# Kernel optimization log

Hardware: AMD Instinct MI355X
Metric: run time of the kernel (lower is better)

Reference implementation:

```python
"""Hybrid bidirectional encoder layer: macaron SwiGLU pair around a gated parallel token-mixing sub-layer
(dilated sliding-window attention mixture + FNet Fourier mixing + memory cross-attention), sandwich RMSNorm,
shared T5 relative-position bias table.

Inputs: x_prompt (BATCH, SEQ, D_MODEL), x_sample (DEC_BATCH, DEC_SEQ, D_MODEL),
        mem_prompt (BATCH, MEM_TOKENS, D_MODEL), mem_sample (DEC_BATCH, MEM_TOKENS, D_MODEL), weights.
Outputs: (y_prompt (BATCH, SEQ, D_MODEL), y_sample (DEC_BATCH, DEC_SEQ, D_MODEL)).
"""
import math
import jax, jax.numpy as jnp
from jax import lax

D_MODEL = 2048
BATCH = 16
SEQ = 2048
DEPTH = 1
DEC_BATCH = 4
DEC_SEQ = 4096

DILATED_GROUPS = ((128, 1), (512, 4), (2048, 16))
N_DIL_GROUPS = 3
GROUP_HEADS = 4
ATTN_HEAD_DIM = 128
ATTN_HEADS = N_DIL_GROUPS * GROUP_HEADS
ATTN_WIDTH = ATTN_HEADS * ATTN_HEAD_DIM
ATTN_OUT = GROUP_HEADS * ATTN_HEAD_DIM
FNET_GROUPS = 4
FNET_GROUP_DIM = 256
FNET_WIDTH = FNET_GROUPS * FNET_GROUP_DIM
MEM_TOKENS = 256
MEM_HEADS = 4
MEM_HEAD_DIM = 256
MEM_WIDTH = MEM_HEADS * MEM_HEAD_DIM
IN_WIDTH = 3 * ATTN_WIDTH + FNET_WIDTH + MEM_WIDTH
N_BRANCHES = 3
D_FF = 5632
N_BUCKETS = 32
MAX_EXACT = 8
REL_MAX_DIST = 1024
RMS_EPS = 1e-6
NEG_INF = -1e30


def _rms(x, g):
    xf = x.astype(jnp.float32)
    y = xf * lax.rsqrt(jnp.mean(xf * xf, axis=-1, keepdims=True) + RMS_EPS)
    return (y * g.astype(jnp.float32)).astype(x.dtype)


def _swiglu(h, w_in, w_out):
    a, b = jnp.split(h @ w_in, 2, axis=-1)
    return (jax.nn.silu(a) * b) @ w_out


def _t5_bucket(rel):
    half = N_BUCKETS // 2
    n = jnp.abs(rel)
    nf = jnp.maximum(n, 1).astype(jnp.float32)
    large = MAX_EXACT + (jnp.log(nf / MAX_EXACT) / math.log(REL_MAX_DIST / MAX_EXACT)
                         * (half - MAX_EXACT)).astype(jnp.int32)
    large = jnp.minimum(large, half - 1)
    return jnp.where(rel > 0, half, 0) + jnp.where(n < MAX_EXACT, n, large)


def _dilated_group(q, k, v, window, dil, bias_table):
    B, S, H, E = q.shape
    L = S // dil
    R = window // (2 * dil)
    nblk = -(-L // R)
    Lp = nblk * R

    def sub(t):
        return t.reshape(B, L, dil, H, E).transpose(0, 2, 1, 3, 4)

    qs = jnp.pad(sub(q), ((0, 0), (0, 0), (0, Lp - L), (0, 0), (0, 0))).reshape(B, dil, nblk, R, H, E)

    def key_blocks(t):
        tp = jnp.pad(sub(t), ((0, 0), (0, 0), (R, Lp - L + R), (0, 0), (0, 0)))
        tp = tp.reshape(B, dil, nblk + 2, R, H, E)
        return jnp.concatenate([tp[:, :, :-2], tp[:, :, 1:-1], tp[:, :, 2:]], axis=3)

    kb = key_blocks(k)
    vb = key_blocks(v)
    s_idx = jnp.arange(R)[:, None]
    t_idx = jnp.arange(3 * R)[None, :]
    delta = t_idx - R - s_idx
    bias = bias_table[_t5_bucket(delta * dil)].transpose(2, 0, 1).astype(jnp.float32)
    key_sub = jnp.arange(nblk)[:, None, None] * R - R + t_idx[None]
    valid = (jnp.abs(delta) <= R)[None] & (key_sub >= 0) & (key_sub < L)

    logits = jnp.einsum('bdnqhe,bdnkhe->bdnhqk', qs, kb).astype(jnp.float32) * (E ** -0.5) + bias
    logits = jnp.where(valid[:, None], logits, NEG_INF)
    m = jnp.max(logits, axis=-1, keepdims=True)
    p = jnp.exp(logits - m)
    den = jnp.sum(p, axis=-1, keepdims=True)
    o = jnp.einsum('bdnhqk,bdnkhe->bdnqhe', p / den, vb.astype(jnp.float32))
    lse = (m + jnp.log(den))[..., 0]
    o = o.reshape(B, dil, Lp, H, E)[:, :, :L].transpose(0, 2, 1, 3, 4).reshape(B, S, H, E)
    lse = lse.transpose(0, 1, 2, 4, 3).reshape(B, dil, Lp, H)[:, :, :L].transpose(0, 2, 1, 3).reshape(B, S, H)
    return o, lse


def _dilated_mixture(q, k, v, rel_bias):
    B, S = q.shape[:2]
    outs, lses = [], []
    for g, (window, dil) in enumerate(DILATED_GROUPS):
        o, lse = _dilated_group(q[:, :, g], k[:, :, g], v[:, :, g], window, dil,
                                rel_bias[:, g * GROUP_HEADS:(g + 1) * GROUP_HEADS])
        outs.append(o)
        lses.append(lse)
    alpha = jax.nn.softmax(jnp.stack(lses, axis=0), axis=0)
    o = jnp.sum(alpha[..., None] * jnp.stack(outs, axis=0), axis=0)
    return o.reshape(B, S, ATTN_OUT).astype(q.dtype)


def _fourier(u):
    B, S, _ = u.shape
    ug = u.reshape(B, S, FNET_GROUPS, FNET_GROUP_DIM).astype(jnp.float32)
    f = jnp.fft.fft2(ug, axes=(1, 3), norm="ortho").real
    return f.reshape(B, S, FNET_WIDTH).astype(u.dtype)


def _memory(q_m, mem, mem_norm, w_mem_kv):
    B, S, _ = q_m.shape
    M = mem.shape[1]
    kv = (_rms(mem, mem_norm) @ w_mem_kv).reshape(B, M, 2, MEM_HEADS, MEM_HEAD_DIM)
    q = q_m.reshape(B, S, MEM_HEADS, MEM_HEAD_DIM)
    logits = jnp.einsum('bshe,bmhe->bhsm', q, kv[:, :, 0]).astype(jnp.float32) * (MEM_HEAD_DIM ** -0.5)
    p = jax.nn.softmax(logits, axis=-1)
    o = jnp.einsum('bhsm,bmhe->bshe', p, kv[:, :, 1].astype(jnp.float32))
    return o.reshape(B, S, MEM_WIDTH).astype(q_m.dtype)


def _layer(x, mem, rel_bias, f1_pre, f1_wi, f1_wo, f1_post, mix_pre, mem_norm, w_in, w_mem_kv,
           w_gate, b_gate, w_pa, w_pf, w_pm, w_out, mix_post, f2_pre, f2_wi, f2_wo, f2_post):
    B, S, D = x.shape
    x = x + 0.5 * _rms(_swiglu(_rms(x, f1_pre), f1_wi, f1_wo), f1_post)
    h = _rms(x, mix_pre)
    z = h @ w_in
    qkv_a = z[..., :3 * ATTN_WIDTH].reshape(B, S, 3, N_DIL_GROUPS, GROUP_HEADS, ATTN_HEAD_DIM)
    u_f = z[..., 3 * ATTN_WIDTH:3 * ATTN_WIDTH + FNET_WIDTH]
    q_m = z[..., 3 * ATTN_WIDTH + FNET_WIDTH:]
    a = _dilated_mixture(qkv_a[:, :, 0], qkv_a[:, :, 1], qkv_a[:, :, 2], rel_bias)
    f = _fourier(u_f)
    m = _memory(q_m, mem, mem_norm, w_mem_kv)
    gates = jax.nn.sigmoid((h @ w_gate + b_gate).astype(jnp.float32)).astype(x.dtype).reshape(B, S, N_BRANCHES, D)
    merged = gates[:, :, 0] * (a @ w_pa) + gates[:, :, 1] * (f @ w_pf) + gates[:, :, 2] * (m @ w_pm)
    x = x + _rms(merged @ w_out, mix_post)
    x = x + 0.5 * _rms(_swiglu(_rms(x, f2_pre), f2_wi, f2_wo), f2_post)
    return x


def setup_inputs(seed: int = 0) -> dict:
    key = jax.random.key(seed)
    ks = jax.random.split(key, 32)
    f32 = jnp.float32

    def w(k, shape, fan_in):
        return jax.random.normal(k, shape, f32) * (fan_in ** -0.5)

    def gain(k):
        return 1.0 + 0.01 * jax.random.normal(k, (DEPTH, D_MODEL), f32)

    return {
        "x_prompt": jax.random.normal(ks[0], (BATCH, SEQ, D_MODEL), f32),
        "x_sample": jax.random.normal(ks[1], (DEC_BATCH, DEC_SEQ, D_MODEL), f32),
        "mem_prompt": jax.random.normal(ks[2], (BATCH, MEM_TOKENS, D_MODEL), f32),
        "mem_sample": jax.random.normal(ks[3], (DEC_BATCH, MEM_TOKENS, D_MODEL), f32),
        "rel_bias": 0.1 * jax.random.normal(ks[4], (N_BUCKETS, ATTN_HEADS), f32),
        "ffn1_norm_pre": gain(ks[5]),
        "ffn1_w_in": w(ks[6], (DEPTH, D_MODEL, 2 * D_FF), D_MODEL),
        "ffn1_w_out": w(ks[7], (DEPTH, D_FF, D_MODEL), D_FF),
        "ffn1_norm_post": gain(ks[8]),
        "mix_norm_pre": gain(ks[9]),
        "mem_norm": gain(ks[10]),
        "w_in": w(ks[11], (DEPTH, D_MODEL, IN_WIDTH), D_MODEL),
        "w_mem_kv": w(ks[12], (DEPTH, D_MODEL, 2 * MEM_WIDTH), D_MODEL),
        "w_gate": w(ks[13], (DEPTH, D_MODEL, N_BRANCHES * D_MODEL), D_MODEL),
        "b_gate": 0.01 * jax.random.normal(ks[14], (DEPTH, N_BRANCHES * D_MODEL), f32),
        "w_proj_attn": w(ks[15], (DEPTH, ATTN_OUT, D_MODEL), ATTN_OUT),
        "w_proj_fnet": w(ks[16], (DEPTH, FNET_WIDTH, D_MODEL), FNET_WIDTH),
        "w_proj_mem": w(ks[17], (DEPTH, MEM_WIDTH, D_MODEL), MEM_WIDTH),
        "w_out": w(ks[18], (DEPTH, D_MODEL, D_MODEL), D_MODEL),
        "mix_norm_post": gain(ks[19]),
        "ffn2_norm_pre": gain(ks[20]),
        "ffn2_w_in": w(ks[21], (DEPTH, D_MODEL, 2 * D_FF), D_MODEL),
        "ffn2_w_out": w(ks[22], (DEPTH, D_FF, D_MODEL), D_FF),
        "ffn2_norm_post": gain(ks[23]),
    }


def reference(x_prompt, x_sample, mem_prompt, mem_sample, rel_bias,
              ffn1_norm_pre, ffn1_w_in, ffn1_w_out, ffn1_norm_post,
              mix_norm_pre, mem_norm, w_in, w_mem_kv, w_gate, b_gate,
              w_proj_attn, w_proj_fnet, w_proj_mem, w_out, mix_norm_post,
              ffn2_norm_pre, ffn2_w_in, ffn2_w_out, ffn2_norm_post):
    y_prompt = x_prompt
    y_sample = x_sample
    for l in range(DEPTH):
        lw = (ffn1_norm_pre[l], ffn1_w_in[l], ffn1_w_out[l], ffn1_norm_post[l],
              mix_norm_pre[l], mem_norm[l], w_in[l], w_mem_kv[l], w_gate[l], b_gate[l],
              w_proj_attn[l], w_proj_fnet[l], w_proj_mem[l], w_out[l], mix_norm_post[l],
              ffn2_norm_pre[l], ffn2_w_in[l], ffn2_w_out[l], ffn2_norm_post[l])
        y_prompt = _layer(y_prompt, mem_prompt, rel_bias, *lw)
        y_sample = _layer(y_sample, mem_sample, rel_bias, *lw)
    return (y_prompt, y_sample)
```

## Files before the change

### kernel.hip

```cpp
#include <hip/hip_runtime.h>
#include <hip/hip_cooperative_groups.h>
#include <cstdio>
#include <cstdint>
namespace cg = cooperative_groups;

#ifndef MK_COOP
#define MK_COOP 1
#endif

#define LAS __attribute__((address_space(3)))
typedef unsigned short bf16_t;
typedef short bf16x8 __attribute__((ext_vector_type(8)));
typedef float f32x4 __attribute__((ext_vector_type(4)));
typedef float f32x16 __attribute__((ext_vector_type(16)));
typedef unsigned u32x4 __attribute__((ext_vector_type(4)));
typedef unsigned u32x2 __attribute__((ext_vector_type(2)));

constexpr int TT = 49152, DM = 2048, DFF = 5632, NIN = 6656, NGT = 6144, CH = 16384, NAFM = 2560;
constexpr int TP = 32768;
constexpr float RMS_EPS = 1e-6f;
constexpr float LOG2E = 1.4426950408889634f;
constexpr size_t MiB = 1u << 20;
constexpr size_t WS_W1U = 1 * MiB;
constexpr size_t WS_W1D = WS_W1U + 44 * MiB;
// ... 199 lines not shown
#undef PG8_LDB
#undef PG8_MMA
#undef PG8_WAIT_V
#undef PG8_WAIT_L
#undef PG8_BAR
#undef PG8_SCHED
}
}

struct SchedStd {
    pg8::StaticOrder so; const char* A; const char* B; bf16_t* C; size_t a_tile, b_tile; int ldc, ccols, nt;
    __device__ __forceinline__ bool next(int i, pg8::Unit& u) const {
        pg8::PN p; if (!so.next(i, p)) return false;
        u.A = A + (size_t)p.pm * a_tile; u.B = B + (size_t)p.pn * b_tile; u.C = C + (size_t)p.pm * 256 * ldc + (size_t)p.pn * ccols; u.C2 = nullptr; u.nt = nt; u.aux = p.pn * 256; return true; }
};
struct SchedF1 {
    const char* D; const char* Z; bf16_t* Yt; int S, nunits, G, c;
    __device__ __forceinline__ bool next(int i, pg8::Unit& u) const {
        const int L = i * G + c; if (L >= nunits) return false;
        const int lg = (S == 4096) ? 4 : 3; const int pn = L & ((1 << lg) - 1); int t = L >> lg; const int pm = t & 1; t >>= 1; const int g = t & 3; const int b = t >> 2;
        u.A = D + (size_t)pm * 256 * 256 * 2; u.B = Z + ((size_t)(b * S + pn * 256) * NIN + 4608 + g * 256) * 2;
        u.C = Yt + (size_t)(b * 1024 + g * 256) * (2 * S) + (size_t)pm * S + pn * 256; u.C2 = nullptr; u.nt = 4; u.aux = 0; return true; }
};
struct SchedF2 {
    const char* DS; const char* Yt; bf16_t* AFM; int S, nunits, G, c;
    __device__ __forceinline__ bool next(int i, pg8::Unit& u) const {
        const int L = i * G + c; if (L >= nunits) return false;
        const int lg = (S == 4096) ? 4 : 3; const int pn = L & 3; const int t = L >> 2; const int pm = t & ((1 << lg) - 1); const int b = t >> lg;
        u.A = DS + (size_t)pm * 256 * (2 * S) * 2; u.B = Yt + (size_t)(b * 1024 + pn * 256) * (2 * S) * 2;
        u.C = AFM + (size_t)(b * S + pm * 256) * NAFM + 512 + pn * 256; u.C2 = nullptr; u.nt = (2 * S) >> 6; u.aux = 0; return true; }
};
struct SchedP {
    pg8::StaticOrder so; const char* AFM; const char* WP; bf16_t* Gc;
    __device__ __forceinline__ bool next(int i, pg8::Unit& u) const {
        const int j = i / 3, b = i - 3 * j; pg8::PN p; if (!so.next(j, p)) return false;
        const int koff = (b == 0) ? 0 : (b == 1 ? 512 : 1536);
        u.A = AFM + ((size_t)p.pm * 256 * NAFM + koff) * 2; u.B = WP + ((size_t)p.pn * 256 * NAFM + koff) * 2;
        u.C = Gc + (size_t)p.pm * 256 * NGT + p.pn * 256; u.C2 = u.C + b * 2048; u.nt = (b == 0) ? 8 : 16; u.aux = b + 4 * (b * 2048 + p.pn * 256); return true; }
};

__device__ __forceinline__ void row_op(const bf16_t* y, const float* xin, float* xout, bf16_t* xn, const float* g_post, const float* g_pre, float cres, int lane) {
    float v[32];
#pragma unroll
    for (int j = 0; j < 4; ++j) { const int e0 = j * 512 + lane * 8; const f32x4 a = *(const f32x4*)(xin + e0), b = *(const f32x4*)(xin + e0 + 4);
#pragma unroll
        for (int e = 0; e < 4; ++e) { v[j * 8 + e] = a[e]; v[j * 8 + 4 + e] = b[e]; } }
    if (y) {
        float yv[32]; float ss = 0.f;
#pragma unroll
        for (int j = 0; j < 4; ++j) { const u32x4 w = *(const u32x4*)(y + j * 512 + lane * 8);
            yv[j * 8 + 0] = bf_lo(w.x); yv[j * 8 + 1] = bf_hi(w.x); yv[j * 8 + 2] = bf_lo(w.y); yv[j * 8 + 3] = bf_hi(w.y);
            yv[j * 8 + 4] = bf_lo(w.z); yv[j * 8 + 5] = bf_hi(w.z); yv[j * 8 + 6] = bf_lo(w.w); yv[j * 8 + 7] = bf_hi(w.w); }
#pragma unroll
        for (int i = 0; i < 32; ++i) ss += yv[i] * yv[i];
        ss = wave_sum(ss);
        const float rs = cres * (1.0f / sqrtf(ss * (1.0f / DM) + RMS_EPS));
#pragma unroll
        for (int j = 0; j < 4; ++j) { const int e0 = j * 512 + lane * 8; const f32x4 a = *(const f32x4*)(g_post + e0), b = *(const f32x4*)(g_post + e0 + 4);
#pragma unroll
            for (int e = 0; e < 4; ++e) { v[j * 8 + e] += yv[j * 8 + e] * rs * a[e]; v[j * 8 + 4 + e] += yv[j * 8 + 4 + e] * rs * b[e]; } }
    }
    if (xout) {
#pragma unroll
        for (int j = 0; j < 4; ++j) { const int e0 = j * 512 + lane * 8;
            *(f32x4*)(xout + e0) = (f32x4){v[j * 8 + 0], v[j * 8 + 1], v[j * 8 + 2], v[j * 8 + 3]};
            *(f32x4*)(xout + e0 + 4) = (f32x4){v[j * 8 + 4], v[j * 8 + 5], v[j * 8 + 6], v[j * 8 + 7]}; }
    }
    if (xn) {
        float ss = 0.f;
#pragma unroll
        for (int i = 0; i < 32; ++i) ss += v[i] * v[i];
        ss = wave_sum(ss);
        const float rs = 1.0f / sqrtf(ss * (1.0f / DM) + RMS_EPS);
#pragma unroll
        for (int j = 0; j < 4; ++j) { const int e0 = j * 512 + lane * 8; const f32x4 a = *(const f32x4*)(g_pre + e0), b = *(const f32x4*)(g_pre + e0 + 4);
            u32x4 w; w.x = cvt_pk_bf16(v[j * 8 + 0] * rs * a[0], v[j * 8 + 1] * rs * a[1]); w.y = cvt_pk_bf16(v[j * 8 + 2] * rs * a[2], v[j * 8 + 3] * rs * a[3]);
            w.z = cvt_pk_bf16(v[j * 8 + 4] * rs * b[0], v[j * 8 + 5] * rs * b[1]); w.w = cvt_pk_bf16(v[j * 8 + 6] * rs * b[2], v[j * 8 + 7] * rs * b[3]);
            *(u32x4*)(xn + e0) = w; }
    }
}

__device__ __forceinline__ void transpose_item(const float* W, int N, bf16_t* WT, int ldk, int koff, int row_off, int k0, int n0, LAS float* scr, int lane) {
#pragma unroll 8
    for (int i = 0; i < 32; ++i) { const int kk = 2 * i + (lane >> 5); scr[kk * 33 + (lane & 31)] = W[(size_t)(k0 + kk) * N + n0 + (lane & 31)]; }
    asm volatile("s_waitcnt lgkmcnt(0)" ::: "memory");
    const int c = lane & 7;
#pragma unroll
    for (int j = 0; j < 4; ++j) { const int n = (lane >> 3) + 8 * j; const LAS float* s = scr + (8 * c) * 33 + n;
        u32x4 o; o.x = cvt_pk_bf16(s[0 * 33], s[1 * 33]); o.y = cvt_pk_bf16(s[2 * 33], s[3 * 33]); o.z = cvt_pk_bf16(s[4 * 33], s[5 * 33]); o.w = cvt_pk_bf16(s[6 * 33], s[7 * 33]);
        *(u32x4*)(WT + (size_t)(row_off + n) * ldk + koff + k0 + 8 * c) = o; }
    asm volatile("s_waitcnt lgkmcnt(0)" ::: "memory");
}
__device__ __forceinline__ void convert_weight(const float* W, int K, int N, bf16_t* WT, int ldk, int koff, bool swiglu_perm, LAS float* scr, int gw, int ngw, int lane) {
    const int nblk = N / 32, nitems = (K / 64) * nblk;
    for (int it = gw; it < nitems; it += ngw) {
        const int kb = it / nblk, nb = it - kb * nblk, n0 = nb * 32;
        int row_off = n0;
        if (swiglu_perm) { const int half = (n0 >= DFF) ? 1 : 0; const int n1 = n0 - half * DFF; row_off = (n1 >> 7) * 256 + half * 128 + (n1 & 127); }
        transpose_item(W, N, WT, ldk, koff, row_off - 0, kb * 64, n0, scr, lane);
    }
}

__device__ __forceinline__ int crow(int r, int hi) { return (r & 3) + 8 * (r >> 2) + 4 * hi; }
__device__ __forceinline__ bf16x8 pack8(const f32x16& s, int b) {
    u32x4 w; w.x = cvt_pk_bf16(s[b + 0], s[b + 1]); w.y = cvt_pk_bf16(s[b + 2], s[b + 3]); w.z = cvt_pk_bf16(s[b + 4], s[b + 5]); w.w = cvt_pk_bf16(s[b + 6], s[b + 7]);
    return __builtin_bit_cast(bf16x8, w);
}
__device__ __forceinline__ void dil_attn_unit(bf16_t* z, float* lse, const LAS float* biasL, int S, int unit, int lane) {
    const int h12 = unit >> 9, w = unit & 511;
    const int g = h12 >> 2, sh = 2 * g, L = S >> sh;
    const int spb = S >> 5; const int b = w / spb, v = w - b * spb; const int nlb = L >> 5; const int r = v / nlb, lb = v - r * nlb; const int l0 = lb * 32;
    const int q = lane & 31, hi = lane >> 5; const int lq = l0 + q;
    const size_t seqbase = (size_t)b * S;
    bf16_t* qrow = z + (seqbase + ((size_t)lq << sh) + r) * NIN + h12 * 128;
    bf16x8 qf[8];
#pragma unroll
    for (int ks = 0; ks < 8; ++ks) qf[ks] = *(const bf16x8*)(qrow + ks * 16 + hi * 8);
    f32x16 o[4];
#pragma unroll
    for (int dt = 0; dt < 4; ++dt)
#pragma unroll
        for (int i = 0; i < 16; ++i) o[dt][i] = 0.f;
    float m = -1e30f, lsum = 0.f;
    const float sc = 0.08838834764831845f * LOG2E;
    const LAS float* bl = biasL + h12 * 132 + 64;
    for (int kt = 0; kt < 5; ++kt) {
        const int kl0 = l0 - 64 + kt * 32;
        if (kl0 + 31 < 0 || kl0 >= L) continue;
        int kl = kl0 + q; kl = kl < 0 ? 0 : (kl > L - 1 ? L - 1 : kl);
        const bf16_t* kp = z + (seqbase + ((size_t)kl << sh) + r) * NIN + 1536 + h12 * 128 + hi * 8;
        f32x16 s;
#pragma unroll
        for (int i = 0; i < 16; ++i) s[i] = 0.f;
#pragma unroll
        for (int ks = 0; ks < 8; ++ks) { const bf16x8 kf = *(const bf16x8*)(kp + ks * 16); s = __builtin_amdgcn_mfma_f32_32x32x16_bf16(kf, qf[ks], s, 0, 0, 0); }
        float mx = -1e30f;
#pragma unroll
        for (int i = 0; i < 16; ++i) { const int lk = kl0 + crow(i, hi); const int dl = lk - lq; const bool valid = (dl >= -64) && (dl <= 64) && (lk >= 0) && (lk < L);
            const int di = dl < -64 ? -64 : (dl > 64 ? 64 : dl);
            const float vv = valid ? (s[i] * sc + bl[di]) : -1e30f; s[i] = vv; mx = fmaxf(mx, vv); }
        mx = fmaxf(mx, __shfl_xor(mx, 32));
        const float mn = fmaxf(m, mx); const float f = __builtin_amdgcn_exp2f(m - mn); m = mn;
        float ps = 0.f;
#pragma unroll
        for (int i = 0; i < 16; ++i) { const float p = __builtin_amdgcn_exp2f(s[i] - mn); s[i] = p; ps += p; }
        lsum = lsum * f + ps;
#pragma unroll
        for (int dt = 0; dt < 4; ++dt)
#pragma unroll
            for (int i = 0; i < 16; ++i) o[dt][i] *= f;
        const bf16x8 pa0 = pack8(s, 0), pa1 = pack8(s, 8);
#pragma unroll
        for (int s_ = 0; s_ < 2; ++s_) {
            const bf16_t* vr[8];
#pragma unroll
            for (int i = 0; i < 8; ++i) { int lk = kl0 + crow(8 * s_ + i, hi); lk = lk < 0 ? 0 : (lk > L - 1 ? L - 1 : lk);
                vr[i] = z + (seqbase + ((size_t)lk << sh) + r) * NIN + 3072 + h12 * 128 + q; }
#pragma unroll
            for (int dt = 0; dt < 4; ++dt) { bf16x8 vf;
#pragma unroll
                for (int i = 0; i < 8; ++i) vf[i] = (short)vr[i][dt * 32];
                o[dt] = __builtin_amdgcn_mfma_f32_32x32x16_bf16(vf, s_ ? pa1 : pa0, o[dt], 0, 0, 0); }
        }
    }
    lsum += __shfl_xor(lsum, 32);
    const float inv = 1.0f / lsum;
#pragma unroll
    for (int dt = 0; dt < 4; ++dt)
#pragma unroll
        for (int rg = 0; rg < 4; ++rg) { u32x2 w2; w2.x = cvt_pk_bf16(o[dt][4 * rg + 0] * inv, o[dt][4 * rg + 1] * inv); w2.y = cvt_pk_bf16(o[dt][4 * rg + 2] * inv, o[dt][4 * rg + 3] * inv);
            *(u32x2*)(qrow + dt * 32 + 8 * rg + 4 * hi) = w2; }
    if (hi == 0) lse[(seqbase + ((size_t)lq << sh) + r) * 12 + h12] = m + log2f(lsum);
}
__device__ __forceinline__ void mem_attn_unit(const bf16_t* z, const bf16_t* KVb, bf16_t* afm, int unit, int lane) {
    const int h = unit >> 9, w = unit & 511;
    const int q = lane & 31, hi = lane >> 5;
    const bf16_t* qp = z + (size_t)(w * 32 + q) * NIN + 5632 + h * 256 + hi * 8;
    f32x16 o[8];
#pragma unroll
    for (int dt = 0; dt < 8; ++dt)
#pragma unroll
        for (int i = 0; i < 16; ++i) o[dt][i] = 0.f;
    float m = -1e30f, lsum = 0.f;
    const float sc = 0.0625f * LOG2E;
    for (int kt = 0; kt < 8; ++kt) {
        const bf16_t* kp = KVb + (size_t)(kt * 32 + q) * 2048 + h * 256 + hi * 8;
        f32x16 s;
#pragma unroll
        for (int i = 0; i < 16; ++i) s[i] = 0.f;
#pragma unroll
        for (int ks = 0; ks < 16; ++ks) { const bf16x8 kf = *(const bf16x8*)(kp + ks * 16); const bf16x8 qf = *(const bf16x8*)(qp + ks * 16); s = __builtin_amdgcn_mfma_f32_32x32x16_bf16(kf, qf, s, 0, 0, 0); }
        float mx = -1e30f;
#pragma unroll
        for (int i = 0; i < 16; ++i) { s[i] *= sc; mx = fmaxf(mx, s[i]); }
        mx = fmaxf(mx, __shfl_xor(mx, 32));
        const float mn = fmaxf(m, mx); const float f = __builtin_amdgcn_exp2f(m - mn); m = mn;
        float ps = 0.f;
#pragma unroll
        for (int i = 0; i < 16; ++i) { const float p = __builtin_amdgcn_exp2f(s[i] - mn); s[i] = p; ps += p; }
        lsum = lsum * f + ps;
#pragma unroll
        for (int dt = 0; dt < 8; ++dt)
#pragma unroll
            for (int i = 0; i < 16; ++i) o[dt][i] *= f;
        const bf16x8 pa0 = pack8(s, 0), pa1 = pack8(s, 8);
#pragma unroll
        for (int s_ = 0; s_ < 2; ++s_) {
            const bf16_t* vb = KVb + (size_t)(kt * 32) * 2048 + 1024 + h * 256 + q;
#pragma unroll
            for (int dt = 0; dt < 8; ++dt) { bf16x8 vf;
#pragma unroll
                for (int i = 0; i < 8; ++i) vf[i] = (short)vb[(size_t)crow(8 * s_ + i, hi) * 2048 + dt * 32];
                o[dt] = __builtin_amdgcn_mfma_f32_32x32x16_bf16(vf, s_ ? pa1 : pa0, o[dt], 0, 0, 0); }
        }
    }
    lsum += __shfl_xor(lsum, 32);
    const float inv = 1.0f / lsum;
    bf16_t* op = afm + (size_t)(w * 32 + q) * NAFM + 1536 + h * 256;
#pragma unroll
    for (int dt = 0; dt < 8; ++dt)
#pragma unroll
        for (int rg = 0; rg < 4; ++rg) { u32x2 w2; w2.x = cvt_pk_bf16(o[dt][4 * rg + 0] * inv, o[dt][4 * rg + 1] * inv); w2.y = cvt_pk_bf16(o[dt][4 * rg + 2] * inv, o[dt][4 * rg + 3] * inv);
            *(u32x2*)(op + dt * 32 + 8 * rg + 4 * hi) = w2; }
}

__device__ __forceinline__ int t5_bucket(int rel) {
    const int n = rel < 0 ? -rel : rel; const float nf = (float)(n < 1 ? 1 : n);
    int large = 8 + (int)(logf(nf / 8.0f) / 4.852030263919617f * 8.0f); large = large < 15 ? large : 15;
    return (rel > 0 ? 16 : 0) + (n < 8 ? n : large);
}


struct Args { const float* in[24]; float* out; unsigned char* ws; int ph_lo, ph_hi, coop, pad; };
constexpr int N_PHASES = 28;

__global__ void __launch_bounds__(512, 2) mk_fwd(Args args) {
    extern __shared__ __attribute__((aligned(16))) unsigned char lds_raw[];
    LAS unsigned char* lds = (LAS unsigned char*)lds_raw;
    const int G = gridDim.x, bx = blockIdx.x;
    unsigned char* ws = args.ws;
    float* out = args.out;
    bf16_t* XN = (bf16_t*)(ws + WS_XN); bf16_t* Hb = (bf16_t*)(ws + WS_H);
    bf16_t* ZG = (bf16_t*)(ws + WS_ZG); bf16_t* AFM = (bf16_t*)(ws + WS_AFM); bf16_t* YT = (bf16_t*)(ws + WS_YT); float* LSE = (float*)(ws + WS_LSE);
    bf16_t* DS2 = (bf16_t*)(ws + WS_DS2); bf16_t* DS4 = (bf16_t*)(ws + WS_DS4); bf16_t* D256 = (bf16_t*)(ws + WS_D256);
    bf16_t* MEMN = (bf16_t*)(ws + WS_MEMN); bf16_t* KV = (bf16_t*)(ws + WS_KV);
#if MK_COOP
    cg::grid_group grid = cg::this_grid();
#endif

    for (int ph = args.ph_lo; ph < args.ph_hi; ++ph) {
        int tid = threadIdx.x; asm volatile("" : "+v"(tid));
        const int lane = tid & 63, wave = __builtin_amdgcn_readfirstlane(tid >> 6);
        const int gw = bx * 8 + wave, ngw = G * 8;
        const bool mix = (ph >= 4 && ph < 25);
        const int chunk = mix ? (ph - 4) / 7 : 0, mk = mix ? (ph - 4) % 7 : -1;
        const int S = (chunk == 2) ? 4096 : 2048, nseq = (chunk == 2) ? 4 : 8;
        const size_t crow0 = (size_t)chunk * CH;

        if (ph == 0) {
            LAS float* scr = (LAS float*)(lds + wave * 16384);
            convert_weight(args.in[6], DM, 2 * DFF, (bf16_t*)(ws + WS_W1U), DM, 0, true, scr, gw, ngw, lane);
            convert_weight(args.in[7], DFF, DM, (bf16_t*)(ws + WS_W1D), DFF, 0, false, scr, gw, ngw, lane);
            convert_weight(args.in[21], DM, 2 * DFF, (bf16_t*)(ws + WS_W2U), DM, 0, true, scr, gw, ngw, lane);
            convert_weight(args.in[22], DFF, DM, (bf16_t*)(ws + WS_W2D), DFF, 0, false, scr, gw, ngw, lane);
            convert_weight(args.in[11], DM, NIN, (bf16_t*)(ws + WS_WIN), DM, 0, false, scr, gw, ngw, lane);
            convert_weight(args.in[13], DM, NGT, (bf16_t*)(ws + WS_WG), DM, 0, false, scr, gw, ngw, lane);
            convert_weight(args.in[12], DM, DM, (bf16_t*)(ws + WS_WKV), DM, 0, false, scr, gw, ngw, lane);
            convert_weight(args.in[15], 512, DM, (bf16_t*)(ws + WS_WP), NAFM, 0, false, scr, gw, ngw, lane);
            convert_weight(args.in[16], 1024, DM, (bf16_t*)(ws + WS_WP), NAFM, 512, false, scr, gw, ngw, lane);
            convert_weight(args.in[17], 1024, DM, (bf16_t*)(ws + WS_WP), NAFM, 1536, false, scr, gw, ngw, lane);
            convert_weight(args.in[18], DM, DM, (bf16_t*)(ws + WS_WO), DM, 0, false, scr, gw, ngw, lane);
            for (int row = gw; row < TT; row += ngw) {
                const float* xr = (row < TP) ? args.in[0] + (size_t)row * DM : args.in[1] + (size_t)(row - TP) * DM;
                row_op(nullptr, xr, nullptr, XN + (size_t)row * DM, nullptr, args.in[5], 0.f, lane);
            }
        }
#ifndef DIS_G1
        if (ph == 1 || ph == 25) {
            SchedStd Sd; Sd.so.init(TT, 2 * DFF, G, bx); Sd.A = (const char*)XN; Sd.B = (const char*)(ws + (ph == 1 ? WS_W1U : WS_W2U)); Sd.C = Hb;
            Sd.a_tile = (size_t)256 * DM * 2; Sd.b_tile = (size_t)256 * DM * 2; Sd.ldc = DFF; Sd.ccols = 128; Sd.nt = DM / 64;
            pg8::EpiSwiGLU E{DFF};
            pg8::gemm_phase<pg8::EpiSwiGLU, SchedStd>(lds, tid, DM, DM, Sd, E);
        }
#endif
#ifndef DIS_G2
        if (ph == 2 || ph == 26 || mk == 0 || mk == 5) {
            const int nrep = (ph == 4) ? 2 : 1;
            for (int rep = 0; rep < nrep; ++rep) {
                SchedStd Sd; int lda, ldb;
                if (ph == 2 || ph == 26) { Sd.so.init(TT, DM, G, bx); Sd.A = (const char*)Hb; Sd.B = (const char*)(ws + (ph == 2 ? WS_W1D : WS_W2D)); Sd.C = XN; lda = DFF; ldb = DFF; Sd.ldc = DM; Sd.nt = DFF / 64; }
                else if (mk == 0 && rep == 0) { Sd.so.init(CH, NIN, G, bx); Sd.A = (const char*)(XN + crow0 * DM); Sd.B = (const char*)(ws + WS_WIN); Sd.C = ZG; lda = DM; ldb = DM; Sd.ldc = NIN; Sd.nt = DM / 64; }
                else if (mk == 0) { Sd.so.init(5120, DM, G, bx); Sd.A = (const char*)MEMN; Sd.B = (const char*)(ws + WS_WKV); Sd.C = KV; lda = DM; ldb = DM; Sd.ldc = DM; Sd.nt = DM / 64; }
                else { Sd.so.init(CH, DM, G, bx); Sd.A = (const char*)ZG; Sd.B = (const char*)(ws + WS_WO); Sd.C = YT; lda = NGT; ldb = DM; Sd.ldc = DM; Sd.nt = DM / 64; }
                Sd.a_tile = (size_t)256 * lda * 2; Sd.b_tile = (size_t)256 * ldb * 2; Sd.ccols = 256;
                pg8::EpiStore<0> E{Sd.ldc, nullptr};
                pg8::gemm_phase<pg8::EpiStore<0>, SchedStd>(lds, tid, lda, ldb, Sd, E);
            }
        }
#endif
#ifndef DIS_R3
        if (ph == 3) {
            for (int row = gw; row < TT; row += ngw) {
                const float* xr = (row < TP) ? args.in[0] + (size_t)row * DM : args.in[1] + (size_t)(row - TP) * DM;
                row_op(XN + (size_t)row * DM, xr, out + (size_t)row * DM, XN + (size_t)row * DM, args.in[8], args.in[9], 0.5f, lane);
            }
            for (int row = gw; row < 5120; row += ngw) {
                const float* xr = (row < 4096) ? args.in[2] + (size_t)row * DM : args.in[3] + (size_t)(row - 4096) * DM;
                row_op(nullptr, xr, nullptr, MEMN + (size_t)row * DM, nullptr, args.in[10], 0.f, lane);
            }
            const int gt = bx * 512 + tid, ngt = G * 512;
            for (int which = 0; which < 2; ++which) {
                const int SS = which ? 4096 : 2048; bf16_t* DS = which ? DS4 : DS2; const float scl = which ? 0.015625f : 0.022097086912079608f; const float inv = 2.0f / (float)SS;
                const int per_row = (2 * SS) / 8, total = SS * per_row;
                for (int idx = gt; idx < total; idx += ngt) { const int j = idx / per_row, k8 = (idx - j * per_row) * 8; float vv[8];
#pragma unroll
                    for (int e = 0; e < 8; ++e) { const int k = k8 + e; const int kk = k & (SS - 1); const int mm = (j * kk) & (SS - 1); const float x = (float)mm * inv;
                        vv[e] = (k >= SS) ? -sinpif(x) * scl : cospif(x) * scl; }
                    u32x4 w; w.x = cvt_pk_bf16(vv[0], vv[1]); w.y = cvt_pk_bf16(vv[2], vv[3]); w.z = cvt_pk_bf16(vv[4], vv[5]); w.w = cvt_pk_bf16(vv[6], vv[7]);
                    *(u32x4*)(DS + (size_t)j * (2 * SS) + k8) = w; }
            }
            for (int idx = gt; idx < 512 * 256 / 8; idx += ngt) { const int mrow = idx / 32, c8 = (idx - mrow * 32) * 8; float vv[8];
#pragma unroll
                for (int e = 0; e < 8; ++e) { const int cc = c8 + e; const int mm = ((mrow & 255) * cc) & 255; const float x = (float)mm * (2.0f / 256.0f);
                    vv[e] = (mrow >= 256) ? sinpif(x) * 0.0625f : cospif(x) * 0.0625f; }
                u32x4 w; w.x = cvt_pk_bf16(vv[0], vv[1]); w.y = cvt_pk_bf16(vv[2], vv[3]); w.z = cvt_pk_bf16(vv[4], vv[5]); w.w = cvt_pk_bf16(vv[6], vv[7]);
                *(u32x4*)(D256 + (size_t)mrow * 256 + c8) = w; }
        }
#endif
#ifndef DIS_M1
        if (mk == 1) {
#ifndef DIS_F1
            { SchedF1 Sf{(const char*)D256, (const char*)ZG, YT, S, nseq * 4 * 2 * (S >> 8), G, bx};
              pg8::EpiStore<0> E{2 * S, nullptr};
              pg8::gemm_phase<pg8::EpiStore<0>, SchedF1>(lds, tid, 256, NIN, Sf, E); }
#endif
            LAS float* biasL = (LAS float*)lds;
#ifndef DIS_BIAS
            for (int idx = tid; idx < 12 * 129; idx += 512) { const int h12 = idx / 129, dd = idx - h12 * 129 - 64; const int g = h12 >> 2;
                biasL[h12 * 132 + dd + 64] = args.in[4][t5_bucket(dd * (1 << (2 * g))) * 12 + h12] * LOG2E; }
#endif
            __syncthreads();
#ifndef DIS_DIL
            for (int u = gw; u < 12 * 512; u += ngw) dil_attn_unit(ZG, LSE, biasL, S, u, lane);
#endif
#ifndef DIS_MEM
            for (int u = gw; u < 4 * 512; u += ngw) { const int w = u & 511; const int bglob = (chunk == 2 ? 16 : chunk * 8) + (w * 32) / S;
                mem_attn_unit(ZG, KV + (size_t)bglob * 256 * 2048, AFM, u, lane); }
#endif
            __syncthreads();
        }
#endif
#ifndef DIS_M2
        if (mk == 2) {
            { SchedF2 Sf{(const char*)(chunk == 2 ? DS4 : DS2), (const char*)YT, AFM, S, nseq * (S >> 8) * 4, G, bx};
              pg8::EpiStore<0> E{NAFM, nullptr};
              pg8::gemm_phase<pg8::EpiStore<0>, SchedF2>(lds, tid, 2 * S, 2 * S, Sf, E); }
            for (int t = gw; t < CH; t += ngw) { const int j = lane >> 4, e0 = (lane & 15) * 8;
                const float l0 = LSE[(size_t)t * 12 + j], l1 = LSE[(size_t)t * 12 + 4 + j], l2 = LSE[(size_t)t * 12 + 8 + j];
                const float mxl = fmaxf(l0, fmaxf(l1, l2)); float w0 = __builtin_amdgcn_exp2f(l0 - mxl), w1 = __builtin_amdgcn_exp2f(l1 - mxl), w2 = __builtin_amdgcn_exp2f(l2 - mxl);
                const float iw = 1.0f / (w0 + w1 + w2); w0 *= iw; w1 *= iw; w2 *= iw;
                const bf16_t* zr = ZG + (size_t)t * NIN + j * 128 + e0;
                const u32x4 a = *(const u32x4*)zr, b = *(const u32x4*)(zr + 512), c = *(const u32x4*)(zr + 1024);
                u32x4 o;
                o.x = cvt_pk_bf16(w0 * bf_lo(a.x) + w1 * bf_lo(b.x) + w2 * bf_lo(c.x), w0 * bf_hi(a.x) + w1 * bf_hi(b.x) + w2 * bf_hi(c.x));
                o.y = cvt_pk_bf16(w0 * bf_lo(a.y) + w1 * bf_lo(b.y) + w2 * bf_lo(c.y), w0 * bf_hi(a.y) + w1 * bf_hi(b.y) + w2 * bf_hi(c.y));
                o.z = cvt_pk_bf16(w0 * bf_lo(a.z) + w1 * bf_lo(b.z) + w2 * bf_lo(c.z), w0 * bf_hi(a.z) + w1 * bf_hi(b.z) + w2 * bf_hi(c.z));
                o.w = cvt_pk_bf16(w0 * bf_lo(a.w) + w1 * bf_lo(b.w) + w2 * bf_lo(c.w), w0 * bf_hi(a.w) + w1 * bf_hi(b.w) + w2 * bf_hi(c.w));
                *(u32x4*)(AFM + (size_t)t * NAFM + j * 128 + e0) = o; }
        }
#endif
#ifndef DIS_M3
        if (mk == 3) {
            SchedStd Sd; Sd.so.init(CH, NGT, G, bx); Sd.A = (const char*)(XN + crow0 * DM); Sd.B = (const char*)(ws + WS_WG); Sd.C = ZG;
            Sd.a_tile = (size_t)256 * DM * 2; Sd.b_tile = (size_t)256 * DM * 2; Sd.ldc = NGT; Sd.ccols = 256; Sd.nt = DM / 64;
            pg8::EpiStore<0> E{NGT, nullptr};
            pg8::gemm_phase<pg8::EpiStore<0>, SchedStd>(lds, tid, DM, DM, Sd, E);
        }
#endif
#ifndef DIS_M4
        if (mk == 4) {
            SchedP Sp; Sp.so.init(CH, DM, G, bx); Sp.AFM = (const char*)AFM; Sp.WP = (const char*)(ws + WS_WP); Sp.Gc = ZG;
            pg8::EpiGateRMW E{NGT, args.in[14]};
            pg8::gemm_phase<pg8::EpiGateRMW, SchedP>(lds, tid, NAFM, NAFM, Sp, E);
        }
#endif
#ifndef DIS_R6
        if (mk == 6 || ph == 27) {
            const int r0 = (ph == 27) ? 0 : (int)crow0, nr = (ph == 27) ? TT : CH;
            for (int row = gw; row < nr; row += ngw) { const size_t gr = (size_t)(r0 + row);
                const bf16_t* yr = (ph == 27) ? XN + gr * DM : YT + (size_t)row * DM;
                row_op(yr, out + gr * DM, out + gr * DM, (ph == 27) ? nullptr : XN + gr * DM, (ph == 27 ? args.in[23] : args.in[19]), args.in[20], ph == 27 ? 0.5f : 1.0f, lane); }
        }
#endif

#if MK_COOP
        if (ph + 1 < args.ph_hi) grid.sync();
#endif
    }
}

extern "C" void kernel_launch(void* const* d_in, const int* in_sizes, int n_in, void* d_out, int out_size, void* d_ws, size_t ws_size, hipStream_t stream) {
    static int grid = 0;
    if (grid == 0) {
        if (n_in != 24 || out_size != TT * DM || ws_size < WS_END) { fprintf(stderr, "kernel_launch: unexpected shapes (n_in %d out %d ws %zu)\n", n_in, out_size, ws_size); grid = -1; return; }
        int dev = 0, cus = 0, per_cu = 0;
        hipGetDevice(&dev); hipDeviceGetAttribute(&cus, hipDeviceAttributeMultiprocessorCount, dev);
        if (hipFuncSetAttribute((const void*)mk_fwd, hipFuncAttributeMaxDynamicSharedMemorySize, LDS_BYTES) != hipSuccess) { fprintf(stderr, "kernel_launch: hipFuncSetAttribute failed\n"); grid = -1; return; }
        if (hipOccupancyMaxActiveBlocksPerMultiprocessor(&per_cu, (const void*)mk_fwd, 512, LDS_BYTES) != hipSuccess || per_cu < 1) { fprintf(stderr, "kernel_launch: occupancy query says %d\n", per_cu); per_cu = 1; }
        (void)hipGetLastError();
        grid = cus * 1;
    }
    if (grid < 0) return;
    Args a{};
    for (int i = 0; i < 24; ++i) a.in[i] = (const float*)d_in[i];
    a.out = (float*)d_out; a.ws = (unsigned char*)d_ws;
#if MK_COOP
    a.ph_lo = 0; a.ph_hi = N_PHASES; a.coop = 1;
    void* kargs[] = {&a};
    hipError_t e = hipLaunchCooperativeKernel((const void*)mk_fwd, dim3(grid), dim3(512), kargs, LDS_BYTES, stream);
    if (e != hipSuccess) fprintf(stderr, "cooperative launch failed: %s (grid %d)\n", hipGetErrorString(e), grid);
#else
    for (int ph = 0; ph < N_PHASES; ++ph) {
        a.ph_lo = ph; a.ph_hi = ph + 1; a.coop = 0;
        hipLaunchKernelGGL(mk_fwd, dim3(grid), dim3(512), LDS_BYTES, stream, a);
    }
#endif
}
```

Before: 11.07 ms.

## Replace grid.sync with hierarchical per-XCD barrier and vectorize attention V loads

Adds a two-level barrier: blocks first count arrivals per XCD, and one leader per XCD then joins a top-level counter. After the first phase this barrier replaces cooperative grid.sync, aiming to cut the cost of the many phase synchronisations. The dilated and memory attention units now load V rows as wide vectors and repack them with byte permutes instead of gathering scalar bf16 values, and output stores are widened. This adds a memset of the barrier words in the workspace, a spin timeout, and a PROBE_DUP debug hook that is off by default. It risks correctness if the barrier words overlap workspace data or the XCC id mapping is wrong.

```diff
diff --git a/kernel.hip b/kernel.hip
--- a/kernel.hip
+++ b/kernel.hip
@@ -375,24 +375,28 @@
         const bf16x8 pa0 = pack8(s, 0), pa1 = pack8(s, 8);
 #pragma unroll
         for (int s_ = 0; s_ < 2; ++s_) {
-            const bf16_t* vr[8];
+            u32x2 vv[8];
 #pragma unroll
             for (int i = 0; i < 8; ++i) { int lk = kl0 + crow(8 * s_ + i, hi); lk = lk < 0 ? 0 : (lk > L - 1 ? L - 1 : lk);
-                vr[i] = z + (seqbase + ((size_t)lk << sh) + r) * NIN + 3072 + h12 * 128 + q; }
-#pragma unroll
-            for (int dt = 0; dt < 4; ++dt) { bf16x8 vf;
-#pragma unroll
-                for (int i = 0; i < 8; ++i) vf[i] = (short)vr[i][dt * 32];
-                o[dt] = __builtin_amdgcn_mfma_f32_32x32x16_bf16(vf, s_ ? pa1 : pa0, o[dt], 0, 0, 0); }
+                vv[i] = *(const u32x2*)(z + (seqbase + ((size_t)lk << sh) + r) * NIN + 3072 + h12 * 128 + 4 * q); }
+#pragma unroll
+            for (int dt = 0; dt < 4; ++dt) { u32x4 w;
+                const unsigned sel = (dt & 1) ? 0x07060302u : 0x05040100u;
+                if (dt < 2) { w.x = __builtin_amdgcn_perm(vv[1].x, vv[0].x, sel); w.y = __builtin_amdgcn_perm(vv[3].x, vv[2].x, sel); w.z = __builtin_amdgcn_perm(vv[5].x, vv[4].x, sel); w.w = __builtin_amdgcn_perm(vv[7].x, vv[6].x, sel); }
+                else        { w.x = __builtin_amdgcn_perm(vv[1].y, vv[0].y, sel); w.y = __builtin_amdgcn_perm(vv[3].y, vv[2].y, sel); w.z = __builtin_amdgcn_perm(vv[5].y, vv[4].y, sel); w.w = __builtin_amdgcn_perm(vv[7].y, vv[6].y, sel); }
+                o[dt] = __builtin_amdgcn_mfma_f32_32x32x16_bf16(__builtin_bit_cast(bf16x8, w), s_ ? pa1 : pa0, o[dt], 0, 0, 0); }
         }
     }
     lsum += __shfl_xor(lsum, 32);
     const float inv = 1.0f / lsum;
 #pragma unroll
-    for (int dt = 0; dt < 4; ++dt)
-#pragma unroll
-        for (int rg = 0; rg < 4; ++rg) { u32x2 w2; w2.x = cvt_pk_bf16(o[dt][4 * rg + 0] * inv, o[dt][4 * rg + 1] * inv); w2.y = cvt_pk_bf16(o[dt][4 * rg + 2] * inv, o[dt][4 * rg + 3] * inv);
-            *(u32x2*)(qrow + dt * 32 + 8 * rg + 4 * hi) = w2; }
+    for (int rg = 0; rg < 4; ++rg) {
+        u32x4 w0, w1;
+        w0.x = cvt_pk_bf16(o[0][4 * rg + 0] * inv, o[1][4 * rg + 0] * inv); w0.y = cvt_pk_bf16(o[2][4 * rg + 0] * inv, o[3][4 * rg + 0] * inv);
+        w0.z = cvt_pk_bf16(o[0][4 * rg + 1] * inv, o[1][4 * rg + 1] * inv); w0.w = cvt_pk_bf16(o[2][4 * rg + 1] * inv, o[3][4 * rg + 1] * inv);
+        w1.x = cvt_pk_bf16(o[0][4 * rg + 2] * inv, o[1][4 * rg + 2] * inv); w1.y = cvt_pk_bf16(o[2][4 * rg + 2] * inv, o[3][4 * rg + 2] * inv);
+        w1.z = cvt_pk_bf16(o[0][4 * rg + 3] * inv, o[1][4 * rg + 3] * inv); w1.w = cvt_pk_bf16(o[2][4 * rg + 3] * inv, o[3][4 * rg + 3] * inv);
+        *(u32x4*)(qrow + 32 * rg + 16 * hi) = w0; *(u32x4*)(qrow + 32 * rg + 16 * hi + 8) = w1; }
     if (hi == 0) lse[(seqbase + ((size_t)lq << sh) + r) * 12 + h12] = m + log2f(lsum);
 }
 __device__ __forceinline__ void mem_attn_unit(const bf16_t* z, const bf16_t* KVb, bf16_t* afm, int unit, int lane) {
@@ -429,22 +433,24 @@
         const bf16x8 pa0 = pack8(s, 0), pa1 = pack8(s, 8);
 #pragma unroll
         for (int s_ = 0; s_ < 2; ++s_) {
-            const bf16_t* vb = KVb + (size_t)(kt * 32) * 2048 + 1024 + h * 256 + q;
-#pragma unroll
-            for (int dt = 0; dt < 8; ++dt) { bf16x8 vf;
-#pragma unroll
-                for (int i = 0; i < 8; ++i) vf[i] = (short)vb[(size_t)crow(8 * s_ + i, hi) * 2048 + dt * 32];
-                o[dt] = __builtin_amdgcn_mfma_f32_32x32x16_bf16(vf, s_ ? pa1 : pa0, o[dt], 0, 0, 0); }
+            const bf16_t* vb = KVb + (size_t)(kt * 32) * 2048 + 1024 + h * 256 + 8 * q;
+            u32x4 vv[8];
+#pragma unroll
+            for (int i = 0; i < 8; ++i) vv[i] = *(const u32x4*)(vb + (size_t)crow(8 * s_ + i, hi) * 2048);
+#pragma unroll
+            for (int dt = 0; dt < 8; ++dt) { u32x4 w;
+                const unsigned sel = (dt & 1) ? 0x07060302u : 0x05040100u; const int c = dt >> 1;
+                w.x = __builtin_amdgcn_perm(vv[1][c], vv[0][c], sel); w.y = __builtin_amdgcn_perm(vv[3][c], vv[2][c], sel); w.z = __builtin_amdgcn_perm(vv[5][c], vv[4][c], sel); w.w = __builtin_amdgcn_perm(vv[7][c], vv[6][c], sel);
+                o[dt] = __builtin_amdgcn_mfma_f32_32x32x16_bf16(__builtin_bit_cast(bf16x8, w), s_ ? pa1 : pa0, o[dt], 0, 0, 0); }
         }
     }
     lsum += __shfl_xor(lsum, 32);
     const float inv = 1.0f / lsum;
     bf16_t* op = afm + (size_t)(w * 32 + q) * NAFM + 1536 + h * 256;
 #pragma unroll
-    for (int dt = 0; dt < 8; ++dt)
-#pragma unroll
-        for (int rg = 0; rg < 4; ++rg) { u32x2 w2; w2.x = cvt_pk_bf16(o[dt][4 * rg + 0] * inv, o[dt][4 * rg + 1] * inv); w2.y = cvt_pk_bf16(o[dt][4 * rg + 2] * inv, o[dt][4 * rg + 3] * inv);
-            *(u32x2*)(op + dt * 32 + 8 * rg + 4 * hi) = w2; }
+    for (int r = 0; r < 16; ++r) {
+        u32x4 w; w.x = cvt_pk_bf16(o[0][r] * inv, o[1][r] * inv); w.y = cvt_pk_bf16(o[2][r] * inv, o[3][r] * inv); w.z = cvt_pk_bf16(o[4][r] * inv, o[5][r] * inv); w.w = cvt_pk_bf16(o[6][r] * inv, o[7][r] * inv);
+        *(u32x4*)(op + 8 * crow(r, hi)) = w; }
 }
 
 __device__ __forceinline__ int t5_bucket(int rel) {
@@ -453,6 +459,67 @@
     return (rel > 0 ? 16 : 0) + (n < 8 ? n : large);
 }
 
+
+#define XB_TMO      128
+#define XB_XCNT(j)  (256  + 64 * (j))
+#define XB_XSUB(j)  (1280 + 64 * (j))
+#define XB_XGEN(j)  (2304 + 64 * (j))
+#define XB_TOP      3328
+#define XB_TOPGEN   3392
+#define XCD_BAR_WORDS 3456
+#define XB_SPIN_CAP (1u << 22)
+__device__ __forceinline__ unsigned xb_ld(unsigned* p)              { return __hip_atomic_load(p, __ATOMIC_RELAXED, __HIP_MEMORY_SCOPE_AGENT); }
+__device__ __forceinline__ unsigned xb_add(unsigned* p, unsigned v) { return __hip_atomic_fetch_add(p, v, __ATOMIC_RELAXED, __HIP_MEMORY_SCOPE_AGENT); }
+__device__ __forceinline__ unsigned xb_xcc_id() { return (unsigned)__builtin_amdgcn_s_getreg((3 << 11) | 20) & 0xFu; }
+#define XB_SPIN(cond, bar) do { unsigned _sp = 0; while (cond) { __builtin_amdgcn_s_sleep(1); \
+    if ((++_sp & 255u) == 0u) { if (xb_ld(&(bar)[XB_TMO])) break; if (_sp > XB_SPIN_CAP) { atomicAdd(&(bar)[XB_TMO], 1u); break; } } } } while (0)
+struct XcdBarrier { unsigned* bar; unsigned x; volatile LAS unsigned* st; };
+__device__ __forceinline__ XcdBarrier xcd_barrier_post(unsigned* bar, volatile LAS unsigned* st) {
+    XcdBarrier b; b.bar = bar; b.x = xb_xcc_id(); b.st = st;
+    if (threadIdx.x == 0) (void)xb_add(&bar[XB_XCNT(b.x)], 1u);
+    return b;
+}
+__device__ __forceinline__ void xcd_barrier_complete(unsigned* bar, unsigned x, unsigned& nloc, unsigned& nx) {
+    const unsigned G = gridDim.x * gridDim.y * gridDim.z;
+    unsigned sum, cnt, mine, sp = 0u;
+    for (;;) {
+        sum = 0u; cnt = 0u; mine = 0u;
+#pragma unroll
+        for (unsigned j = 0; j < 16; ++j) { const unsigned c = xb_ld(&bar[XB_XCNT(j)]); sum += c; cnt += (c > 0u) ? 1u : 0u; mine = (j == x) ? c : mine; }
+        if (sum == G) break;
+        __builtin_amdgcn_s_sleep(1);
+        if ((++sp & 255u) == 0u) { if (xb_ld(&bar[XB_TMO])) break; if (sp > XB_SPIN_CAP) { atomicAdd(&bar[XB_TMO], 1u); break; } }
+    }
+    nloc = mine > 0u ? mine : 1u; nx = cnt > 0u ? cnt : 1u;
+}
+__device__ __forceinline__ void xcd_barrier(const XcdBarrier& b) {
+    asm volatile("s_waitcnt vmcnt(0)" ::: "memory");
+    __syncthreads();
+    if (threadIdx.x == 0) {
+        unsigned* bar = b.bar;
+        __builtin_amdgcn_s_waitcnt(0);
+        unsigned nloc = b.st[0], nx = b.st[1];
+        if (nloc == 0u) { xcd_barrier_complete(bar, b.x, nloc, nx); b.st[0] = nloc; b.st[1] = nx; }
+        const unsigned old = xb_add(&bar[XB_XSUB(b.x)], 1u);
+        const unsigned gen = old / nloc;
+        if (old + 1u == (gen + 1u) * nloc) {
+            __builtin_amdgcn_fence(__ATOMIC_RELEASE, "agent");
+            asm volatile("s_waitcnt vmcnt(0)" ::: "memory");
+            const unsigned og = xb_add(&bar[XB_TOP], 1u);
+            const unsigned tg = og / nx;
+            if (og + 1u == (tg + 1u) * nx) xb_add(&bar[XB_TOPGEN], 1u);
+            else XB_SPIN(xb_ld(&bar[XB_TOPGEN]) == tg, bar);
+            __builtin_amdgcn_fence(__ATOMIC_ACQUIRE, "agent");
+            xb_add(&bar[XB_XGEN(b.x)], 1u);
+            asm volatile("s_waitcnt vmcnt(0)" ::: "memory");
+        } else {
+            XB_SPIN(xb_ld(&bar[XB_XGEN(b.x)]) == gen, bar);
+            __builtin_amdgcn_fence(__ATOMIC_ACQUIRE, "agent");
+            asm volatile("s_waitcnt vmcnt(0)" ::: "memory");
+        }
+    }
+    __syncthreads();
+}
 
 struct Args { const float* in[24]; float* out; unsigned char* ws; int ph_lo, ph_hi, coop, pad; };
 constexpr int N_PHASES = 28;
@@ -469,9 +536,17 @@
     bf16_t* MEMN = (bf16_t*)(ws + WS_MEMN); bf16_t* KV = (bf16_t*)(ws + WS_KV);
 #if MK_COOP
     cg::grid_group grid = cg::this_grid();
-#endif
-
-    for (int ph = args.ph_lo; ph < args.ph_hi; ++ph) {
+    volatile LAS unsigned* xst = (volatile LAS unsigned*)(lds + 131072 + 64);
+    if (threadIdx.x < 2) xst[threadIdx.x] = 0u;
+    __syncthreads();
+    const XcdBarrier xbar = xcd_barrier_post((unsigned*)ws, xst);
+#endif
+
+#ifndef PROBE_DUP
+#define PROBE_DUP 1000
+#endif
+    for (int pi = args.ph_lo; pi < args.ph_hi; ++pi) {
+        const int ph = (pi <= PROBE_DUP) ? pi : pi - 1;
         int tid = threadIdx.x; asm volatile("" : "+v"(tid));
         const int lane = tid & 63, wave = __builtin_amdgcn_readfirstlane(tid >> 6);
         const int gw = bx * 8 + wave, ngw = G * 8;
@@ -617,7 +692,7 @@
 #endif
 
 #if MK_COOP
-        if (ph + 1 < args.ph_hi) grid.sync();
+        if (pi + 1 < args.ph_hi) { if (pi == args.ph_lo) grid.sync(); else xcd_barrier(xbar); }
 #endif
     }
 }
@@ -638,7 +713,8 @@
     for (int i = 0; i < 24; ++i) a.in[i] = (const float*)d_in[i];
     a.out = (float*)d_out; a.ws = (unsigned char*)d_ws;
 #if MK_COOP
-    a.ph_lo = 0; a.ph_hi = N_PHASES; a.coop = 1;
+    (void)hipMemsetAsync(d_ws, 0, 16384, stream);
+    a.ph_lo = 0; a.ph_hi = N_PHASES + (PROBE_DUP < 1000 ? 1 : 0); a.coop = 1;
     void* kargs[] = {&a};
     hipError_t e = hipLaunchCooperativeKernel((const void*)mk_fwd, dim3(grid), dim3(512), kargs, LDS_BYTES, stream);
     if (e != hipSuccess) fprintf(stderr, "cooperative launch failed: %s (grid %d)\n", hipGetErrorString(e), grid);
```

After: 10.65 ms. -3.8%, faster.
